# Performance work log

Measured on AMD Instinct MI355X. Metric: run time of the kernel, lower is better.

Reference implementation:

```python
"""Hybrid bidirectional encoder trunk: DEPTH layers of parallel head-group token mixing
(differential attention | LongNet dilated sliding-window attention | 2-D neighbourhood attention)
followed by a gated conv-MLP, every sub-layer adaLN-modulated by a per-sequence vector c.

Inputs:  x (BATCH, SEQ, D_MODEL) float32, c (BATCH, D_MODEL) float32, plus per-layer parameters.
Output:  (BATCH, SEQ, D_MODEL) float32.
"""
import math
import jax, jax.numpy as jnp
from jax import lax
import numpy as np

D_MODEL = 1024
BATCH = 2
SEQ = 16384
DEPTH = 2

HEAD_DIM = 64
MIX_WIDTH = D_MODEL
N_HEADS_TOTAL = MIX_WIDTH // HEAD_DIM
N_HEADS_DIFF = N_HEADS_TOTAL // 4
N_HEADS_DIL = (N_HEADS_TOTAL - N_HEADS_DIFF) // 2
N_HEADS_NA = N_HEADS_TOTAL - N_HEADS_DIFF - N_HEADS_DIL
DIFF_QK_DIM = HEAD_DIM // 2
DIL_PATTERNS = ((128, 1), (512, 4), (2048, 16))
GRID_W = 64
NA_KH = 8
NA_KW = 16
D_FF = 2816
CONV_W = 3
ROPE_THETA = 10000.0
Q_BLOCK = 128
EPS = 1e-6
NEG = -1e30


def rms_norm(x, g):
    xf = x.astype(jnp.float32)
    y = xf * lax.rsqrt(jnp.mean(xf * xf, axis=-1, keepdims=True) + EPS)
    return y.astype(x.dtype) * g


def rope(x, pos):
    half = x.shape[-1] // 2
    inv = ROPE_THETA ** (-jnp.arange(half, dtype=jnp.float32) / half)
    ang = pos[..., None] * inv
    cos, sin = jnp.cos(ang), jnp.sin(ang)
    x1 = x[..., :half].astype(jnp.float32)
    x2 = x[..., half:].astype(jnp.float32)
    return jnp.concatenate([x1 * cos - x2 * sin, x2 * cos + x1 * sin], axis=-1).astype(x.dtype)


def diff_attention(q, k, v, diff_lambda, subln_g, layer_idx):
    B, H, S, _, DQK = q.shape
    DH = v.shape[-1]
    lam_init = 0.8 - 0.6 * math.exp(-0.3 * layer_idx)
    lq1, lk1, lq2, lk2 = diff_lambda[0], diff_lambda[1], diff_lambda[2], diff_lambda[3]
    lam = (jnp.exp(jnp.sum(lq1 * lk1).astype(jnp.float32))
           - jnp.exp(jnp.sum(lq2 * lk2).astype(jnp.float32)) + lam_init)
    scale = DQK ** -0.5
    n_blk = S // Q_BLOCK
    qb = q.reshape(B, H, n_blk, Q_BLOCK, 2, DQK).transpose(2, 0, 1, 3, 4, 5)

    def block(qi):
        s = jnp.einsum('bhqmd,bhkmd->bhmqk', qi, k).astype(jnp.float32) * scale
        p = jax.nn.softmax(s, axis=-1)
        a = p[:, :, 0] - lam * p[:, :, 1]
        return jnp.einsum('bhqk,bhkd->bhqd', a.astype(v.dtype), v)

    o = lax.map(block, qb)
    o = o.transpose(1, 2, 0, 3, 4).reshape(B, H, S, DH)
    return rms_norm(o, subln_g) * (1.0 - lam_init)


def banded_window_attention(q, k, v, r):
    lead = q.shape[:-2]
    L, DH = q.shape[-2:]
    n = -(-L // r)
    padl = [(0, 0)] * len(lead)
    qb = jnp.pad(q, padl + [(0, n * r - L), (0, 0)]).reshape(*lead, n, r, DH)

    def key_blocks(t):
        tp = jnp.pad(t, padl + [(r, (n + 1) * r - L), (0, 0)]).reshape(*lead, n + 2, r, DH)
        return jnp.concatenate([tp[..., :-2, :, :], tp[..., 1:-1, :, :], tp[..., 2:, :, :]], axis=-2)

    kb, vb = key_blocks(k), key_blocks(v)
    qi = jnp.arange(r)[:, None]
    kj = jnp.arange(3 * r)[None, :]
    key_pos = jnp.arange(n)[:, None, None] * r - r + kj
    mask = (kj >= qi) & (kj <= qi + 2 * r) & (key_pos >= 0) & (key_pos < L)
    s = jnp.einsum('...nqd,...nkd->...nqk', qb, kb).astype(jnp.float32) * (DH ** -0.5)
    s = jnp.where(mask, s, NEG)
    m = jnp.max(s, axis=-1, keepdims=True)
    p = jnp.exp(s - m)
    den = jnp.sum(p, axis=-1)
    o = jnp.einsum('...nqk,...nkd->...nqd', (p / den[..., None]).astype(v.dtype), vb)
    lse = m[..., 0] + jnp.log(den)
    return o.reshape(*lead, n * r, DH)[..., :L, :], lse.reshape(*lead, n * r)[..., :L]


def dilated_attention(q, k, v):
    B, H, S, DH = q.shape
    outs, lses = [], []
    for window, dil in DIL_PATTERNS:
        r = window // (2 * dil)
        L = S // dil

        def split(t):
            return t.reshape(B, H, L, dil, DH).transpose(0, 1, 3, 2, 4)

        o, lse = banded_window_attention(split(q), split(k), split(v), r)
        outs.append(o.transpose(0, 1, 3, 2, 4).reshape(B, H, S, DH))
        lses.append(lse.transpose(0, 1, 3, 2).reshape(B, H, S))
    w = jax.nn.softmax(jnp.stack(lses, axis=0), axis=0)
    out = jnp.sum(w[..., None] * jnp.stack(outs, axis=0).astype(jnp.float32), axis=0)
    return out.astype(q.dtype)


def neighborhood_attention(q, k, v, rpb):
    B, H, S, DH = q.shape
    rows = S // GRID_W
    kh = min(NA_KH, rows)
    kw = NA_KW
    qg = q.reshape(B, H, rows, GRID_W, DH)
    kg = k.reshape(B, H, rows, GRID_W, DH)
    vg = v.reshape(B, H, rows, GRID_W, DH)
    r = jnp.arange(rows)
    row_start = jnp.clip(r - kh // 2, 0, rows - kh)
    key_rows = row_start[:, None] + jnp.arange(kh)[None, :]
    kr = kg[:, :, key_rows]
    vr = vg[:, :, key_rows]
    col = jnp.arange(GRID_W)
    col_start = jnp.clip(col - kw // 2, 0, GRID_W - kw)
    col_mask = (col[None, :] >= col_start[:, None]) & (col[None, :] < col_start[:, None] + kw)
    dr = key_rows - r[:, None] + (NA_KH - 1)
    dc = jnp.clip(col[None, :] - col[:, None], -(kw - 1), kw - 1) + (NA_KW - 1)
    bias = rpb[:, dr[:, None, :, None], dc[None, :, None, :]]
    s = jnp.einsum('bhrqd,bhrjkd->bhrqjk', qg, kr).astype(jnp.float32) * (DH ** -0.5)
    s = s + bias[None].astype(jnp.float32)
    s = jnp.where(col_mask[:, None, :], s, NEG)
    p = jax.nn.softmax(s.reshape(B, H, rows, GRID_W, kh * GRID_W), axis=-1)
    o = jnp.einsum('bhrqn,bhrnd->bhrqd', p.astype(v.dtype), vr.reshape(B, H, rows, kh * GRID_W, DH))
    return o.reshape(B, H, S, DH)


def hybrid_mixer(h, w_in, diff_lambda, diff_subln, na_rpb, w_out, layer_idx):
    B, S, _ = h.shape
    proj = h @ w_in
    wa, wb, wc = N_HEADS_DIFF * HEAD_DIM, N_HEADS_DIL * HEAD_DIM, N_HEADS_NA * HEAD_DIM
    offs = np.cumsum([wa, wa, wa, wb, wb, wb, wc, wc, wc])[:-1].tolist()
    qa, ka, va, qb, kb, vb, qc, kc, vc = jnp.split(proj, offs, axis=-1)
    pos = jnp.arange(S, dtype=jnp.float32)

    def heads(t, n_h):
        return t.reshape(B, S, n_h, HEAD_DIM).transpose(0, 2, 1, 3)

    def diff_heads(t):
        return t.reshape(B, S, N_HEADS_DIFF, 2, DIFF_QK_DIM).transpose(0, 2, 1, 3, 4)

    def merge(o):
        return o.transpose(0, 2, 1, 3).reshape(B, S, -1)

    o_a = diff_attention(rope(diff_heads(qa), pos[:, None]), rope(diff_heads(ka), pos[:, None]),
                         heads(va, N_HEADS_DIFF), diff_lambda, diff_subln, layer_idx)
    o_b = dilated_attention(rope(heads(qb, N_HEADS_DIL), pos), rope(heads(kb, N_HEADS_DIL), pos),
                            heads(vb, N_HEADS_DIL))
    o_c = neighborhood_attention(heads(qc, N_HEADS_NA), heads(kc, N_HEADS_NA), heads(vc, N_HEADS_NA), na_rpb)
    o = jnp.concatenate([merge(o_a), merge(o_b), merge(o_c)], axis=-1)
    return o @ w_out


def conv_glu_ffn(h, w_up, conv_w, conv_b, w_down):
    S = h.shape[1]
    g, u = jnp.split(h @ w_up, 2, axis=-1)
    pad = CONV_W // 2
    gp = jnp.pad(g, ((0, 0), (pad, pad), (0, 0)))
    gc = conv_b
    for j in range(CONV_W):
        gc = gc + gp[:, j:j + S] * conv_w[j]
    return (jax.nn.silu(gc) * u) @ w_down


def setup_inputs(seed: int = 0) -> dict:
    key = jax.random.key(seed)
    ks = jax.random.split(key, 16)
    D = D_MODEL

    def nrm(k, shape, s):
        return jax.random.normal(k, shape, jnp.float32) * s

    return {
        "x": nrm(ks[0], (BATCH, SEQ, D), 1.0),
        "c": nrm(ks[1], (BATCH, D), 1.0),
        "w_ada": nrm(ks[2], (DEPTH, D, 6 * D), 0.5 * D ** -0.5),
        "b_ada": nrm(ks[3], (DEPTH, 6 * D), 0.02),
        "g_attn": 1.0 + nrm(ks[4], (DEPTH, D), 0.02),
        "w_in": nrm(ks[5], (DEPTH, D, 3 * MIX_WIDTH), D ** -0.5),
        "diff_lambda": nrm(ks[6], (DEPTH, 4, DIFF_QK_DIM), 0.1),
        "diff_subln": 1.0 + nrm(ks[7], (DEPTH, HEAD_DIM), 0.02),
        "na_rpb": nrm(ks[8], (DEPTH, N_HEADS_NA, 2 * NA_KH - 1, 2 * NA_KW - 1), 0.1),
        "w_out": nrm(ks[9], (DEPTH, MIX_WIDTH, D), MIX_WIDTH ** -0.5),
        "g_ffn": 1.0 + nrm(ks[10], (DEPTH, D), 0.02),
        "w_up": nrm(ks[11], (DEPTH, D, 2 * D_FF), D ** -0.5),
        "conv_w": nrm(ks[12], (DEPTH, CONV_W, D_FF), CONV_W ** -0.5),
        "conv_b": nrm(ks[13], (DEPTH, D_FF), 0.02),
        "w_down": nrm(ks[14], (DEPTH, D_FF, D), D_FF ** -0.5),
        "g_final": 1.0 + nrm(ks[15], (D,), 0.02),
    }


def reference(x, c, w_ada, b_ada, g_attn, w_in, diff_lambda, diff_subln, na_rpb, w_out,
              g_ffn, w_up, conv_w, conv_b, w_down, g_final):
    for l in range(DEPTH):
        mod = jax.nn.silu(c) @ w_ada[l] + b_ada[l]
        sh_a, sc_a, gt_a, sh_f, sc_f, gt_f = [m[:, None, :] for m in jnp.split(mod, 6, axis=-1)]
        h = rms_norm(x, g_attn[l]) * (1.0 + sc_a) + sh_a
        x = x + gt_a * hybrid_mixer(h, w_in[l], diff_lambda[l], diff_subln[l], na_rpb[l], w_out[l], l)
        h = rms_norm(x, g_ffn[l]) * (1.0 + sc_f) + sh_f
        x = x + gt_f * conv_glu_ffn(h, w_up[l], conv_w[l], conv_b[l], w_down[l])
    return rms_norm(x, g_final)
```

## Files before the change

kernel.hip:

```cpp
#include <hip/hip_runtime.h>
#include <hip/hip_cooperative_groups.h>
#include <cstdio>
#include <cstring>
#include <type_traits>
namespace cg = cooperative_groups;

#ifndef COOP
#define COOP 1
#endif

#define DI __device__ __forceinline__
#define LAS __attribute__((address_space(3)))
typedef unsigned short u16;
using bf16x8 = __attribute__((ext_vector_type(8))) short;
using s16x4  = __attribute__((ext_vector_type(4))) short;
using f32x16 = __attribute__((ext_vector_type(16))) float;
using f32x4  = __attribute__((ext_vector_type(4))) float;
typedef int v8i_t __attribute__((ext_vector_type(8)));
typedef __bf16 bf2_t __attribute__((ext_vector_type(2)));
typedef float f2_t __attribute__((ext_vector_type(2)));
#define MFMA32(a, b, c) __builtin_amdgcn_mfma_f32_32x32x16_bf16((a), (b), (c), 0, 0, 0)

constexpr int S = 16384, NTOK = 32768, DFF = 2816, NPROJ = 3072;
constexpr int NTHR = 512, NWAVE = 8;
// ... 200 lines not shown
        *(float4*)(fout + (size_t)row * 1024 + col) = y;
      }
    }
  }
}

namespace pg8 {
constexpr int BM = 256, BK = 64, HALF = 128, HTB = HALF * BK * 2, NXCD = 8, WGM = 8;
DI int lds_byte(int r, int c) { const int st = (r >> 4) * 2 + (c >> 5), rr = r & 15, cc = c & 31, ob = rr * 64 + cc * 2; return st * 1024 + (ob ^ (((ob >> 9) & 1) << 5)); }
DI void stage_rc(int b, int& R, int& C) { const int st = b / 1024, sb = b % 1024, swz = sb ^ (((sb >> 9) & 1) << 5); R = (st >> 1) * 16 + swz / 64; C = (st & 1) * 32 + (swz % 64) / 2; }
struct Unit { int pm, pn; };
struct StaticOrder {
  int nM, nN, nwg, G, c;
  DI void init(int nM_, int nN_, int G_, int c_) { nM = nM_; nN = nN_; nwg = nM * nN; G = G_; c = c_; }
  DI bool next(int i, Unit& u) const {
    const long L = (long)i * G + c; if (L >= nwg) return false;
    int wgid = (int)L; { const int q = nwg / NXCD, r = nwg % NXCD, xcd = wgid % NXCD, off = wgid / NXCD; wgid = (xcd < r ? xcd * (q + 1) : r * (q + 1) + (xcd - r) * q) + off; }
    const int nig = WGM * nN, gid = wgid / nig, fm = gid * WGM, gsz = (nM - fm) < WGM ? (nM - fm) : WGM;
    u.pm = fm + ((wgid % nig) % gsz); u.pn = (wgid % nig) / gsz; return true;
  }
};
struct AMapPlain { static constexpr int HALF_ROWS = 128; static DI int row(int R) { return R; } static DI long tile_row0(int pm) { return (long)pm * 256; } };
struct AMapHalo  { static constexpr int HALF_ROWS = 124; static DI int row(int R) { return 62 * (R >> 6) + (R & 63); } static DI long tile_row0(int pm) { const int b = pm / 67, ti = pm % 67; return (long)b * S + 248 * ti - 1; } };

template <class AMap, class Epi>
DI void gemm_phase(LAS unsigned char* lds, const u16* Aptr, const u16* Btptr, int K, const StaticOrder& SO, const Epi& E) {
  const int tid = otid(), wid = __builtin_amdgcn_readfirstlane(tid >> 6), lane = tid & 63, wr = wid >> 2, wc = wid & 3, fr = lane & 15, fq = lane >> 4;
  const int nt = K / BK;
  unsigned voffA[2], voffB[2];
#pragma unroll
  for (int i = 0; i < 2; ++i) { int R, C; stage_rc(tid * 16 + i * 8192, R, C);
    voffA[i] = (unsigned)(AMap::row(R) * K + C) * 2u; voffB[i] = (unsigned)(R * K + C) * 2u; }
  const size_t kstep = (size_t)(BK * 2);
  const size_t hstepA = (size_t)AMap::HALF_ROWS * K * 2, hstepB = (size_t)HALF * K * 2;
  const size_t tstepB = 2 * hstepB;
  const size_t rowB = (size_t)K * 2;
  const unsigned ldsw = (unsigned)wid * 1024u;
  const int aoff = lds_byte(wr * 64 + fr, fq * 8), boff = lds_byte(wc * 32 + fr, fq * 8);
#define PG8_SA(b, h) (((b) * 2 + (h)) * HTB)
#define PG8_SB(b, h) ((4 + (b) * 2 + (h)) * HTB)
#define PG8_STAGE(bufoff, gbase, voff) do { _Pragma("unroll") for (int _i = 0; _i < 2; ++_i) \
        __builtin_amdgcn_global_load_lds((const unsigned*)((const char*)(gbase) + (voff)[_i]), (LAS unsigned*)(lds + (bufoff) + ldsw + _i * 8192), 16, 0, 0); } while (0)
#define PG8_LDA(dst, b, h) do { _Pragma("unroll") for (int m = 0; m < 4; ++m) _Pragma("unroll") for (int k = 0; k < 2; ++k) dst[m][k] = *(const LAS bf16x8*)(lds + PG8_SA(b, h) + aoff + m * 2048 + k * 1024); } while (0)
#define PG8_LDB(dst, b, h) do { _Pragma("unroll") for (int n = 0; n < 2; ++n) _Pragma("unroll") for (int k = 0; k < 2; ++k) dst[n][k] = *(const LAS bf16x8*)(lds + PG8_SB(b, h) + boff + n * 2048 + k * 1024); } while (0)
#define PG8_MMA(ai, bj, At, Bt) do { __builtin_amdgcn_s_setprio(1); _Pragma("unroll") for (int m = 0; m < 4; ++m) _Pragma("unroll") for (int n = 0; n < 2; ++n) _Pragma("unroll") for (int k = 0; k < 2; ++k) \
        acc[ai][bj][m][n] = __builtin_amdgcn_mfma_f32_16x16x32_bf16(Bt[n][k], At[m][k], acc[ai][bj][m][n], 0, 0, 0); __builtin_amdgcn_s_setprio(0); } while (0)
#define PG8_WAIT_V(n) asm volatile("s_waitcnt vmcnt(" #n ")" ::: "memory")
#define PG8_WAIT_L(n) asm volatile("s_waitcnt lgkmcnt(" #n ")" ::: "memory")
#define PG8_BAR __builtin_amdgcn_s_barrier()
#define PG8_SCHED __builtin_amdgcn_sched_barrier(0)
  Unit cur, nxt; int ui = 0;
  if (!SO.next(0, cur)) return;
  f32x4 acc[2][2][4][2];
#pragma unroll
  for (int a = 0; a < 2; ++a)
#pragma unroll
    for (int b = 0; b < 2; ++b)
#pragma unroll
      for (int m = 0; m < 4; ++m)
#pragma unroll
        for (int n = 0; n < 2; ++n) acc[a][b][m][n] = (f32x4){0.f, 0.f, 0.f, 0.f};
  bf16x8 At[4][2], B0[2][2], B1[2][2];
  const char* cA = (const char*)Aptr + AMap::tile_row0(cur.pm) * (long)rowB; const char* cB = (const char*)Btptr + (size_t)cur.pn * tstepB;
  PG8_STAGE(PG8_SB(0, 0), cB, voffB); PG8_STAGE(PG8_SA(0, 0), cA, voffA); PG8_STAGE(PG8_SB(0, 1), cB + hstepB, voffB); PG8_STAGE(PG8_SA(0, 1), cA + hstepA, voffA);
  if (wr == 1) PG8_BAR;
  PG8_WAIT_V(4); PG8_BAR;
  PG8_STAGE(PG8_SB(1, 0), cB + kstep, voffB); PG8_STAGE(PG8_SA(1, 0), cA + kstep, voffA); PG8_STAGE(PG8_SB(1, 1), cB + hstepB + kstep, voffB);
  PG8_WAIT_V(6); PG8_BAR;
  for (;;) {
    const bool has_next = SO.next(ui + 1, nxt);
    const char* nA = has_next ? (const char*)Aptr + AMap::tile_row0(nxt.pm) * (long)rowB : cA; const char* nB = has_next ? (const char*)Btptr + (size_t)nxt.pn * tstepB : cB;
    for (int t = 0; t < nt; t += 2) {
      const bool last = (t == nt - 2);
      const char* a1 = cA + (size_t)(t + 1) * kstep;
      const char* a2 = last ? nA : cA + (size_t)(t + 2) * kstep; const char* b2 = last ? nB : cB + (size_t)(t + 2) * kstep;
      const char* a3 = a2 + kstep; const char* b3 = b2 + kstep;
      PG8_LDB(B0, 0, 0); PG8_SCHED; PG8_LDA(At, 0, 0); PG8_STAGE(PG8_SA(1, 1), a1 + hstepA, voffA);
      PG8_WAIT_L(8); PG8_BAR; PG8_WAIT_L(0); PG8_MMA(0, 0, At, B0); PG8_BAR; PG8_SCHED;
      PG8_LDB(B1, 0, 1); PG8_STAGE(PG8_SB(0, 0), b2, voffB);
      PG8_BAR; PG8_WAIT_L(0); PG8_MMA(0, 1, At, B1); PG8_BAR;
      PG8_LDA(At, 0, 1); PG8_STAGE(PG8_SA(0, 0), a2, voffA);
      PG8_BAR; PG8_WAIT_L(0); PG8_MMA(1, 0, At, B0); PG8_BAR; PG8_SCHED;
      PG8_STAGE(PG8_SB(0, 1), b2 + hstepB, voffB);
      PG8_WAIT_V(6); PG8_BAR; PG8_MMA(1, 1, At, B1); PG8_BAR;
      PG8_LDB(B0, 1, 0); PG8_SCHED; PG8_LDA(At, 1, 0); PG8_STAGE(PG8_SA(0, 1), a2 + hstepA, voffA);
      PG8_WAIT_L(8); PG8_BAR; PG8_WAIT_L(0); PG8_MMA(0, 0, At, B0); PG8_BAR; PG8_SCHED;
      PG8_LDB(B1, 1, 1); PG8_STAGE(PG8_SB(1, 0), b3, voffB);
      PG8_BAR; PG8_WAIT_L(0); PG8_MMA(0, 1, At, B1); PG8_BAR;
      PG8_LDA(At, 1, 1); PG8_STAGE(PG8_SA(1, 0), a3, voffA);
      PG8_BAR; PG8_WAIT_L(0); PG8_MMA(1, 0, At, B0); PG8_BAR; PG8_SCHED;
      PG8_STAGE(PG8_SB(1, 1), b3 + hstepB, voffB);
      PG8_WAIT_V(6); PG8_BAR; PG8_MMA(1, 1, At, B1); PG8_BAR;
    }
    E(acc, cur, wr, wc, fr, fq);
    if (!has_next) break;
#pragma unroll
    for (int a = 0; a < 2; ++a)
#pragma unroll
      for (int b = 0; b < 2; ++b)
#pragma unroll
        for (int m = 0; m < 4; ++m)
#pragma unroll
          for (int n = 0; n < 2; ++n) acc[a][b][m][n] = (f32x4){0.f, 0.f, 0.f, 0.f};
    cur = nxt; cA = nA; cB = nB; ++ui;
  }
  PG8_WAIT_V(0);
  if (wr == 0) PG8_BAR;
  PG8_BAR;
#undef PG8_SA
#undef PG8_SB
#undef PG8_STAGE
#undef PG8_LDA
#undef PG8_LDB
#undef PG8_MMA
#undef PG8_WAIT_V
#undef PG8_WAIT_L
#undef PG8_BAR
#undef PG8_SCHED
}
}

DI void sincos_big(float ang, float& sn, float& cs) {
  const float c_hi = 1.591549367e-01f, c_lo = 6.420638243e-09f;
  const float rh = ang * c_hi;
  const float e = __builtin_fmaf(ang, c_hi, -rh);
  const float fr = rh - floorf(rh);
  const float rev = fr + (e + ang * c_lo);
  sn = __builtin_amdgcn_sinf(rev);
  cs = __builtin_amdgcn_cosf(rev);
}

struct EpiProj {
  u16* proj; unsigned char* vt8;
  DI void operator()(const f32x4 (&acc)[2][2][4][2], const pg8::Unit& u, int wr, int wc, int fr, int fq) const {
    const f32x4 i16 = *(const f32x4*)(ROPE_INV16 + 4 * fq);
    const f32x4 i32v = *(const f32x4*)(ROPE_INV32 + 16 * (wc & 1) + 4 * fq);
#pragma unroll
    for (int bj = 0; bj < 2; ++bj) {
      const int gcol0 = u.pn * 256 + bj * 128 + wc * 32;
      int mode; float scale = 1.f;
      if (gcol0 < 256) { mode = 1; scale = QSCALE_DIFF; }
      else if (gcol0 < 512) { mode = 1; }
      else if (gcol0 < 768) { mode = 0; }
      else if (gcol0 < 1152) { mode = 2; scale = QSCALE_64; }
      else if (gcol0 < 1536) { mode = 2; }
      else if (gcol0 < 1920) { mode = 0; }
      else if (gcol0 < 2304) { mode = 0; scale = QSCALE_64; }
      else { mode = 0; }
      f32x4 invv;
#pragma unroll
      for (int e = 0; e < 4; ++e) invv[e] = (mode == 1) ? i16[e] : i32v[e];
      int c1, c2;
      if (mode == 2) { const int hb = gcol0 & ~63, g = wc & 1; c1 = hb + 16 * g + 4 * fq; c2 = c1 + 32; }
      else { c1 = gcol0 + 4 * fq; c2 = c1 + 16; }
#pragma unroll
      for (int ai = 0; ai < 2; ++ai)
#pragma unroll
        for (int m = 0; m < 4; ++m) {
          const int row = u.pm * 256 + ai * 128 + wr * 64 + m * 16 + fr;
          f32x4 x1 = acc[ai][bj][m][0], x2 = acc[ai][bj][m][1];
          if (mode != 0) {
            const float pos = (float)(row & (S - 1));
#pragma unroll
            for (int e = 0; e < 4; ++e) {
              const float ang = __fmul_rn(pos, invv[e]);
              float sn, cs; sincos_big(ang, sn, cs);
              const float y1 = x1[e] * cs - x2[e] * sn, y2 = x2[e] * cs + x1[e] * sn;
              x1[e] = y1; x2[e] = y2;
            }
          }
          u16* dp = proj + (size_t)row * NPROJ;
          *(uint2*)(dp + c1) = make_uint2(pack2(x1[0] * scale, x1[1] * scale), pack2(x1[2] * scale, x1[3] * scale));
          *(uint2*)(dp + c2) = make_uint2(pack2(x2[0] * scale, x2[1] * scale), pack2(x2[2] * scale, x2[3] * scale));
          if (gcol0 >= 512 && gcol0 < 768) {
            const int hd = (gcol0 - 512) >> 6, d0 = (gcol0 & 63) + 4 * fq;
            unsigned char* vp = vt8 + ((size_t)((row >> 14) * 4 + hd) * 64 + d0) * S + (row & (S - 1));
            const int w1a = __builtin_amdgcn_cvt_pk_fp8_f32(x1[0], x1[1], 0, false), w1b = __builtin_amdgcn_cvt_pk_fp8_f32(x1[2], x1[3], 0, false);
            const int w2a = __builtin_amdgcn_cvt_pk_fp8_f32(x2[0], x2[1], 0, false), w2b = __builtin_amdgcn_cvt_pk_fp8_f32(x2[2], x2[3], 0, false);
            vp[0] = (unsigned char)(w1a & 0xff); vp[(size_t)S] = (unsigned char)((w1a >> 8) & 0xff); vp[(size_t)2 * S] = (unsigned char)(w1b & 0xff); vp[(size_t)3 * S] = (unsigned char)((w1b >> 8) & 0xff);
            unsigned char* vq = vp + (size_t)16 * S;
            vq[0] = (unsigned char)(w2a & 0xff); vq[(size_t)S] = (unsigned char)((w2a >> 8) & 0xff); vq[(size_t)2 * S] = (unsigned char)(w2b & 0xff); vq[(size_t)3 * S] = (unsigned char)((w2b >> 8) & 0xff);
          }
        }
    }
  }
};

struct EpiResid {
  const float* xold; float* xnew; const float* gate;
  DI void operator()(const f32x4 (&acc)[2][2][4][2], const pg8::Unit& u, int wr, int wc, int fr, int fq) const {
    const int b = (u.pm * 256) >> 14;
    const int col0 = u.pn * 256 + wc * 32 + 4 * fq;
    f32x4 gv[2][2];
#pragma unroll
    for (int bj = 0; bj < 2; ++bj)
#pragma unroll
      for (int n = 0; n < 2; ++n) gv[bj][n] = *(const f32x4*)(gate + b * 6144 + col0 + bj * 128 + n * 16);
#pragma unroll
    for (int ai = 0; ai < 2; ++ai)
#pragma unroll
      for (int m = 0; m < 4; ++m) {
        const size_t off = (size_t)(u.pm * 256 + ai * 128 + wr * 64 + m * 16 + fr) * 1024 + col0;
        f32x4 xo[2][2];
#pragma unroll
        for (int bj = 0; bj < 2; ++bj)
#pragma unroll
          for (int n = 0; n < 2; ++n) xo[bj][n] = *(const f32x4*)(xold + off + bj * 128 + n * 16);
#pragma unroll
        for (int bj = 0; bj < 2; ++bj)
#pragma unroll
          for (int n = 0; n < 2; ++n) *(f32x4*)(xnew + off + bj * 128 + n * 16) = xo[bj][n] + gv[bj][n] * acc[ai][bj][m][n];
        asm volatile("" ::: "memory");
      }
  }
};

DI float dpp_ror1(float v)  { return __builtin_bit_cast(float, __builtin_amdgcn_update_dpp(0, __builtin_bit_cast(int, v), 0x121, 0xf, 0xf, false)); }
DI float dpp_ror15(float v) { return __builtin_bit_cast(float, __builtin_amdgcn_update_dpp(0, __builtin_bit_cast(int, v), 0x12F, 0xf, 0xf, false)); }
struct EpiUp {
  u16* act; const float* cw; const float* cb;
  DI void operator()(const f32x4 (&acc)[2][2][4][2], const pg8::Unit& u, int wr, int wc, int fr, int fq) const {
    const int b = u.pm / 67, ti = u.pm % 67;
#pragma unroll
    for (int n = 0; n < 2; ++n) {
      const int col = u.pn * 128 + wc * 32 + n * 16 + 4 * fq;
      const f32x4 w0 = *(const f32x4*)(cw + col), w1 = *(const f32x4*)(cw + DFF + col), w2 = *(const f32x4*)(cw + 2 * DFF + col), bb = *(const f32x4*)(cb + col);
#pragma unroll
      for (int ai = 0; ai < 2; ++ai) {
        const int tokb = 248 * ti - 1 + 62 * (2 * ai + wr);
        f32x4 g[4];
        if (tokb >= 0 && tokb + 63 < S) {
#pragma unroll
          for (int m = 0; m < 4; ++m) g[m] = acc[ai][0][m][n];
        } else {
#pragma unroll
          for (int m = 0; m < 4; ++m) {
            const int tok = tokb + 16 * m + fr;
            const bool ok = (tok >= 0) && (tok < S);
#pragma unroll
            for (int e = 0; e < 4; ++e) g[m][e] = ok ? acc[ai][0][m][n][e] : 0.f;
          }
        }
#pragma unroll
        for (int m = 0; m < 4; ++m) {
          const int q = 16 * m + fr, tok = tokb + q;
          f32x4 r;
#pragma unroll
          for (int e = 0; e < 4; ++e) {
            const float srcm = (fr == 15 && m > 0) ? g[m > 0 ? m - 1 : 0][e] : g[m][e];
            const float srcp = (fr == 0 && m < 3) ? g[m < 3 ? m + 1 : 3][e] : g[m][e];
            const float gm = dpp_ror1(srcm), gp = dpp_ror15(srcp);
            const float cv = bb[e] + w0[e] * gm + w1[e] * g[m][e] + w2[e] * gp;
            r[e] = cv * __builtin_amdgcn_rcpf(1.f + exp2_hw(-LOG2E * cv)) * acc[ai][1][m][n][e];
          }
          if (q >= 1 && q <= 62 && tok < S)
            *(uint2*)(act + (size_t)(b * S + tok) * DFF + col) = make_uint2(pack2(r[0], r[1]), pack2(r[2], r[3]));
        }
      }
    }
  }
};

constexpr int VROW = 96;
constexpr int VT_WAVE = 64 * VROW;
DI bf16x8 v_frag_tr(const u16* Vb, int kb0, int mb, int sp, int lane) {
  const int i16 = lane & 15, q = i16 >> 2, pp = i16 & 3, blk = (lane >> 4) & 1, hh = lane >> 5;
  const u16* a0 = Vb + (kb0 + 16 * sp + 4 * hh + q) * VROW + (mb * 2 + blk) * 16 + 4 * pp;
  const s16x4 lo = __builtin_amdgcn_ds_read_tr16_b64_v4i16((LAS s16x4*)a0);
  const s16x4 hi = __builtin_amdgcn_ds_read_tr16_b64_v4i16((LAS s16x4*)(a0 + 8 * VROW));
  return __builtin_shufflevector(lo, hi, 0, 1, 2, 3, 4, 5, 6, 7);
}

DI void local_softmax_step(float (&sv)[2][16], float& m_run, float& l_run, f32x16 (&O)[2], bf16x8 (&pk)[2][2]) {
  float tmax = NEGBIG;
#pragma unroll
  for (int h2 = 0; h2 < 2; ++h2)
#pragma unroll
    for (int i = 0; i < 16; ++i) tmax = fmaxf(tmax, sv[h2][i]);
  tmax = fmaxf(tmax, __shfl_xor(tmax, 32));
  const float m_new = fmaxf(m_run, tmax);
  if (__builtin_amdgcn_ballot_w64(m_new > m_run) != 0ull) {
    const float alpha = exp2_hw(m_run - m_new);
    m_run = m_new; l_run *= alpha;
#pragma unroll
    for (int mb = 0; mb < 2; ++mb)
#pragma unroll
      for (int i = 0; i < 16; ++i) O[mb][i] *= alpha;
  }
#pragma unroll
  for (int h2 = 0; h2 < 2; ++h2)
#pragma unroll
    for (int sp = 0; sp < 2; ++sp) {
      unsigned q4[4];
#pragma unroll
      for (int q = 0; q < 4; ++q) {
        const float s0 = sv[h2][8 * sp + 2 * q], s1 = sv[h2][8 * sp + 2 * q + 1];
        const float p0 = exp2_hw(s0 - m_run), p1 = exp2_hw(s1 - m_run);
        l_run += p0; l_run += p1;
        q4[q] = pack2(p0, p1);
      }
      pk[h2][sp] = __builtin_bit_cast(bf16x8, make_uint4(q4[0], q4[1], q4[2], q4[3]));
    }
}
DI void local_store_out(const f32x16 (&O)[2], float l_run, u16* op, int hh) {
  const float l = l_run + __shfl_xor(l_run, 32);
  const float il = 1.f / l;
#pragma unroll
  for (int mb = 0; mb < 2; ++mb)
#pragma unroll
    for (int g = 0; g < 4; ++g) {
      const int d = mb * 32 + 8 * g + 4 * hh;
      *(uint2*)(op + d) = make_uint2(pack2(O[mb][4 * g] * il, O[mb][4 * g + 1] * il), pack2(O[mb][4 * g + 2] * il, O[mb][4 * g + 3] * il));
    }
}

constexpr int KS_STRIDE = 72;
constexpr int KS_BUF = 64 * KS_STRIDE, VS_BUF = 64 * VROW;
DI void swin_attn_item(KP p, int item, u16* sm) {
  const int tid = otid(), lane = tid & 63, w = __builtin_amdgcn_readfirstlane(tid >> 6), r = lane & 31, hh = lane >> 5;
  u16* Ks = sm; u16* Vs = sm + 2 * KS_BUF;
  const int bhp = item >> 6, sub = item & 63;
  const int pat = bhp % 3, bh = bhp / 3, head = bh % 6, b = bh / 6;
  const int sh = 2 * pat, L = S >> sh;
  const int cls = sub >> (6 - sh), pb = sub & ((64 >> sh) - 1);
  const int P = pb * 256;
  const int qp = P + 32 * w + r, tq = cls + (qp << sh);
  const u16* prow = p.proj + (size_t)b * S * NPROJ;
  bf16x8 qf[4];
#pragma unroll
  for (int s = 0; s < 4; ++s) qf[s] = *(const bf16x8*)(prow + (size_t)tq * NPROJ + 768 + head * 64 + s * 16 + 8 * hh);
  f32x16 O[2];
#pragma unroll
  for (int mb = 0; mb < 2; ++mb)
#pragma unroll
    for (int i = 0; i < 16; ++i) O[mb][i] = 0.f;
  float m_run = -1e20f, l_run = 0.f;
  const int key0 = tid >> 3, ch = tid & 7;
  const u16* kg = prow + 1152 + head * 64 + ch * 8;
  auto gk = [&](int j) __attribute__((always_inline)) -> const u16* {
    int kp = P - 64 + 64 * j + key0; kp = kp < 0 ? 0 : (kp > L - 1 ? L - 1 : kp);
    return kg + (size_t)(cls + (kp << sh)) * NPROJ;
  };
  const uint4 k0 = *(const uint4*)gk(0), v0 = *(const uint4*)(gk(0) + 384), k1 = *(const uint4*)gk(1), v1 = *(const uint4*)(gk(1) + 384);
  const uint4 k2 = *(const uint4*)gk(2), v2 = *(const uint4*)(gk(2) + 384), k3 = *(const uint4*)gk(3), v3 = *(const uint4*)(gk(3) + 384);
  const uint4 k4 = *(const uint4*)gk(4), v4 = *(const uint4*)(gk(4) + 384), k5 = *(const uint4*)gk(5), v5 = *(const uint4*)(gk(5) + 384);
  auto lstore = [&](int buf, const uint4& kr, const uint4& vr) __attribute__((always_inline)) {
    *(uint4*)(Ks + buf * KS_BUF + key0 * KS_STRIDE + ch * 8) = kr;
    *(uint4*)(Vs + buf * VS_BUF + key0 * VROW + ch * 8) = vr;
  };
  lstore(0, k0, v0);
  __syncthreads();
  const int jlo = w >> 1;
#pragma unroll
  for (int j = 0; j < 6; ++j) {
    const int buf = j & 1;
    if (j >= jlo && j <= jlo + 2) {
      f32x16 Sc[2];
#pragma unroll
      for (int i = 0; i < 16; ++i) { Sc[0][i] = 0.f; Sc[1][i] = 0.f; }
#pragma unroll
      for (int s = 0; s < 4; ++s)
#pragma unroll
        for (int h2 = 0; h2 < 2; ++h2) {
          const bf16x8 kf = *(const bf16x8*)(Ks + buf * KS_BUF + (h2 * 32 + r) * KS_STRIDE + s * 16 + 8 * hh);
          Sc[h2] = MFMA32(kf, qf[s], Sc[h2]);
        }
      const int dbase = (64 * j - 32 * w) + 4 * hh - r;
      const int kbase = P - 64 + 64 * j + 4 * hh;
      float sv[2][16];
#pragma unroll
      for (int h2 = 0; h2 < 2; ++h2)
#pragma unroll
        for (int i = 0; i < 16; ++i) {
          const int c = h2 * 32 + (i & 3) + 8 * (i >> 2);
          const bool valid = ((unsigned)(dbase + c) <= 128u) && ((unsigned)(kbase + c) < (unsigned)L);
          sv[h2][i] = valid ? Sc[h2][i] : NEGBIG;
        }
      bf16x8 pk[2][2];
      local_softmax_step(sv, m_run, l_run, O, pk);
#pragma unroll
      for (int h2 = 0; h2 < 2; ++h2)
#pragma unroll
        for (int sp = 0; sp < 2; ++sp)
#pragma unroll
          for (int mb = 0; mb < 2; ++mb) {
            const bf16x8 vf = v_frag_tr(Vs + buf * VS_BUF, h2 * 32, mb, sp, lane);
            O[mb] = MFMA32(vf, pk[h2][sp], O[mb]);
          }
    }
    if (j == 0) lstore(1, k1, v1);
    if (j == 1) lstore(0, k2, v2);
    if (j == 2) lstore(1, k3, v3);
    if (j == 3) lstore(0, k4, v4);
    if (j == 4) lstore(1, k5, v5);
    __syncthreads();
  }
  const size_t orow = (size_t)pat * NTOK + (size_t)b * S + tq;
  const float l = l_run + __shfl_xor(l_run, 32);
  if (hh == 0) p.lse[orow * 6 + head] = m_run + __log2f(l);
  local_store_out(O, l_run, p.odil + orow * 384 + head * 64, hh);
}

DI void combine_dil(KP p) {
  const int tid = otid();
  for (int tc = blockIdx.x; tc < 256; tc += gridDim.x) {
#pragma unroll 1
    for (int idx = tid; idx < 128 * 48; idx += NTHR) {
      const int tok = tc * 128 + idx / 48, c8 = idx % 48, head = c8 >> 3;
      float ls[3], wgt[3];
#pragma unroll
      for (int q = 0; q < 3; ++q) ls[q] = p.lse[((size_t)q * NTOK + tok) * 6 + head];
      const float mx = fmaxf(ls[0], fmaxf(ls[1], ls[2]));
      float sum = 0.f;
#pragma unroll
      for (int q = 0; q < 3; ++q) { wgt[q] = exp2_hw(ls[q] - mx); sum += wgt[q]; }
      const float isum = 1.f / sum;
      float acc[8];
#pragma unroll
      for (int e = 0; e < 8; ++e) acc[e] = 0.f;
#pragma unroll
      for (int q = 0; q < 3; ++q) {
        const uint4 v = *(const uint4*)(p.odil + ((size_t)q * NTOK + tok) * 384 + c8 * 8);
        const float wq = wgt[q] * isum;
        acc[0] += wq * bflo(v.x); acc[1] += wq * bfhi(v.x); acc[2] += wq * bflo(v.y); acc[3] += wq * bfhi(v.y);
        acc[4] += wq * bflo(v.z); acc[5] += wq * bfhi(v.z); acc[6] += wq * bflo(v.w); acc[7] += wq * bfhi(v.w);
      }
      *(uint4*)(p.o + (size_t)tok * 1024 + 256 + c8 * 8) = make_uint4(pack2(acc[0], acc[1]), pack2(acc[2], acc[3]), pack2(acc[4], acc[5]), pack2(acc[6], acc[7]));
    }
  }
}

constexpr int RPB_PAD = 48, RPB_LDS = 15 * 31 + 2 * RPB_PAD;
DI void na_attn_item(KP p, int layer, int item, u16* sm) {
  const int tid = otid(), lane = tid & 63, w = __builtin_amdgcn_readfirstlane(tid >> 6), r = lane & 31, hh = lane >> 5;
  u16* Ks = sm; u16* Vs = sm + 2 * KS_BUF;
  const int b = item / (6 * 64), rem = item % (6 * 64), head = rem / 64, g = rem % 64;
  const int rr = 4 * g + (w >> 1), half = w & 1;
  const int tq = rr * 64 + half * 32 + r, qc = half * 32 + r;
  auto rstart = [](int x) { int v = x - 4; return v < 0 ? 0 : (v > 248 ? 248 : v); };
  const int my_rs = rstart(rr), rs_lo = rstart(4 * g), rs_hi = rstart(4 * g + 3) + 7;
  const u16* prow = p.proj + (size_t)b * S * NPROJ;
  const float* rpb = p.na_rpb + ((size_t)layer * 6 + head) * 15 * 31;
  bf16x8 qf[4];
#pragma unroll
  for (int s = 0; s < 4; ++s) qf[s] = *(const bf16x8*)(prow + (size_t)tq * NPROJ + 1920 + head * 64 + s * 16 + 8 * hh);
  int cs = qc - 8; cs = cs < 0 ? 0 : (cs > 48 ? 48 : cs);
  float* rtab = (float*)(sm + 2 * KS_BUF + 2 * VS_BUF);
  for (int i = tid; i < RPB_LDS; i += NTHR) { const int j = i - RPB_PAD; rtab[i] = (j >= 0 && j < 15 * 31) ? rpb[j] * LOG2E : 0.f; }
  const int vbase = 4 * hh - cs;
  f32x16 O[2];
#pragma unroll
  for (int mb = 0; mb < 2; ++mb)
#pragma unroll
    for (int i = 0; i < 16; ++i) O[mb][i] = 0.f;
  float m_run = -1e20f, l_run = 0.f;
  uint4 kr, vr, kr2, vr2, kr3, vr3;
  const int key0 = tid >> 3, ch = tid & 7;
  const u16* kg = prow + (size_t)key0 * NPROJ + 2304 + head * 64 + ch * 8;
  auto gload = [&](int krow, uint4& kd, uint4& vd) __attribute__((always_inline)) {
    const u16* src = kg + (size_t)((krow > 255 ? 255 : krow) * 64) * NPROJ;
    kd = *(const uint4*)src; vd = *(const uint4*)(src + 384);
  };
  auto lstore = [&](int buf) __attribute__((always_inline)) {
    *(uint4*)(Ks + buf * KS_BUF + key0 * KS_STRIDE + ch * 8) = kr;
    *(uint4*)(Vs + buf * VS_BUF + key0 * VROW + ch * 8) = vr;
  };
  gload(rs_lo, kr, vr); lstore(0);
  gload(rs_lo + 1, kr, vr); gload(rs_lo + 2, kr2, vr2);
  __syncthreads();
  for (int krow = rs_lo; krow <= rs_hi; ++krow) {
    const int buf = (krow - rs_lo) & 1;
    gload(krow + 3, kr3, vr3);
    if (krow >= my_rs && krow < my_rs + 8) {
      f32x16 Sc[2];
#pragma unroll
      for (int i = 0; i < 16; ++i) { Sc[0][i] = 0.f; Sc[1][i] = 0.f; }
#pragma unroll
      for (int s = 0; s < 4; ++s)
#pragma unroll
        for (int h2 = 0; h2 < 2; ++h2) {
          const bf16x8 kf = *(const bf16x8*)(Ks + buf * KS_BUF + (h2 * 32 + r) * KS_STRIDE + s * 16 + 8 * hh);
          Sc[h2] = MFMA32(kf, qf[s], Sc[h2]);
        }
      const float* rowp = rtab + RPB_PAD + (krow - rr + 7) * 31 + 15 + 4 * hh - qc;
      float sv[2][16];
#pragma unroll
      for (int h2 = 0; h2 < 2; ++h2)
#pragma unroll
        for (int i = 0; i < 16; ++i) {
          const int c = h2 * 32 + (i & 3) + 8 * (i >> 2);
          const bool valid = (unsigned)(vbase + c) < 16u;
          sv[h2][i] = valid ? (Sc[h2][i] + rowp[c]) : NEGBIG;
        }
      bf16x8 pk[2][2];
      local_softmax_step(sv, m_run, l_run, O, pk);
#pragma unroll
      for (int h2 = 0; h2 < 2; ++h2)
#pragma unroll
        for (int sp = 0; sp < 2; ++sp)
#pragma unroll
          for (int mb = 0; mb < 2; ++mb) {
            const bf16x8 vf = v_frag_tr(Vs + buf * VS_BUF, h2 * 32, mb, sp, lane);
            O[mb] = MFMA32(vf, pk[h2][sp], O[mb]);
          }
    }
    lstore(buf ^ 1);
    kr = kr2; vr = vr2; kr2 = kr3; vr2 = vr3;
    __syncthreads();
  }
  local_store_out(O, l_run, p.o + (size_t)(b * S + tq) * 1024 + 640 + head * 64, hh);
}

DI void kmax_item(KP p, int layer, int kidx) {
  const int tid = otid(); const int gid = kidx * NTHR + tid;
  const int row = gid >> 2, head = gid & 3, b = row >> 14;
  const uint4* kp = (const uint4*)(p.proj + (size_t)row * NPROJ + 256 + head * 64);
  float n0 = 0.f, n1 = 0.f;
#pragma unroll
  for (int c = 0; c < 8; ++c) {
    const uint4 v = kp[c];
    const unsigned e[4] = {v.x, v.y, v.z, v.w};
    float s = 0.f;
#pragma unroll
    for (int q = 0; q < 4; ++q) { const float a = bflo(e[q]), bq = bfhi(e[q]); s += a * a + bq * bq; }
    if (c >= 4) n1 += s; else n0 += s;
  }
#pragma unroll
  for (int o = 4; o <= 32; o <<= 1) { n0 = fmaxf(n0, __shfl_xor(n0, o)); n1 = fmaxf(n1, __shfl_xor(n1, o)); }
  if ((tid & 63) < 4) {
    unsigned* km = p.kmax + layer * 16 + (b * 4 + head) * 2;
    atomicMax(km, __float_as_uint(n0)); atomicMax(km + 1, __float_as_uint(n1));
  }
}

DI void phase_local(KP p, int layer, u16* sm) {
  constexpr int N_DIL = 2304, N_NA = 768, N_KM = 256;
  for (int it = blockIdx.x; it < N_DIL + N_NA + N_KM; it += gridDim.x) {
    __syncthreads();
    if (it < N_DIL) swin_attn_item(p, it, sm);
    else if (it < N_DIL + N_NA) na_attn_item(p, layer, it - N_DIL, sm);
    else kmax_item(p, layer, it - N_DIL - N_NA);
  }
}

constexpr int VL_STRIDE = 80;
constexpr int VL_BUF = 64 * VL_STRIDE;
DI void phase_diff(KP p, int layer, u16* sm) {
  combine_dil(p);
  const int tid = otid(), lane = tid & 63, w = __builtin_amdgcn_readfirstlane(tid >> 6), r = lane & 31, hh = lane >> 5;
  u16* Ks = sm; unsigned char* Vl = (unsigned char*)(sm + 2 * KS_BUF);
  float lam;
  {
    const float* dl = p.diff_lambda + layer * 128;
    float a = 0.f, c2 = 0.f;
    if (lane < 32) { a = dl[lane] * dl[32 + lane]; c2 = dl[64 + lane] * dl[96 + lane]; }
    a = wave_sum(a); c2 = wave_sum(c2);
    lam = __expf(a) - __expf(c2) + p.lam_init[layer];
  }
  const float lam_init = p.lam_init[layer];
  const float* sg = p.diff_subln + layer * 64;
  for (int it = blockIdx.x; it < 512; it += gridDim.x) {
    const int bh = it >> 6, qb = it & 63, b = bh >> 2, head = bh & 3;
    const u16* prow = p.proj + (size_t)b * S * NPROJ;
    const int tq = qb * 256 + w * 32 + r;
    bf16x8 qf[2][2];
    float qn[2];
#pragma unroll
    for (int m = 0; m < 2; ++m) {
      qn[m] = 0.f;
#pragma unroll
      for (int s = 0; s < 2; ++s) {
        qf[m][s] = *(const bf16x8*)(prow + (size_t)tq * NPROJ + head * 64 + m * 32 + s * 16 + 8 * hh);
#pragma unroll
        for (int j = 0; j < 8; ++j) { const float v = bf2f((u16)qf[m][s][j]); qn[m] += v * v; }
      }
      qn[m] += __shfl_xor(qn[m], 32);
    }
    float mbnd[2];
#pragma unroll
    for (int m = 0; m < 2; ++m) {
      const float km = __uint_as_float(p.kmax[layer * 16 + bh * 2 + m]);
      mbnd[m] = fmaxf(sqrtf(qn[m] * km) - 15.f, 0.f);
    }
    const bool noshift = __builtin_amdgcn_ballot_w64(mbnd[0] == 0.f && mbnd[1] == 0.f) == ~0ull;
    f32x16 O[2][2];
#pragma unroll
    for (int m = 0; m < 2; ++m)
#pragma unroll
      for (int mb = 0; mb < 2; ++mb)
#pragma unroll
        for (int i = 0; i < 16; ++i) O[m][mb][i] = 0.f;
    f32x16 L[2];
#pragma unroll
    for (int m = 0; m < 2; ++m)
#pragma unroll
      for (int i = 0; i < 16; ++i) L[m][i] = 0.f;
    v8i_t ones8;
#pragma unroll
    for (int v = 0; v < 8; ++v) ones8[v] = 0x38383838;
    uint4 kr, kr2, kr3; uint2 vr, vr2, vr3;
    const int key0 = tid >> 3, ch = tid & 7;
    const u16* kg = prow + (size_t)key0 * NPROJ + 256 + head * 64 + ch * 8;
    const unsigned char* vg = p.vt8 + ((size_t)bh * 64 + key0) * S + ch * 8;
    auto gload = [&](int kt, uint4& kd, uint2& vd) __attribute__((always_inline)) {
      kd = *(const uint4*)(kg + (size_t)((kt & 255) * 64) * NPROJ);
      vd = *(const uint2*)(vg + (kt & 255) * 64);
    };
    auto lstore = [&](int buf) __attribute__((always_inline)) {
      *(uint4*)(Ks + buf * KS_BUF + key0 * KS_STRIDE + ch * 8) = kr;
      unsigned char* vd = Vl + buf * VL_BUF + key0 * VL_STRIDE + 4 * ch;
      *(unsigned*)vd = vr.x; *(unsigned*)(vd + 32) = vr.y;
    };
    gload(0, kr, vr); lstore(0);
    gload(1, kr, vr); gload(2, kr2, vr2);
    __syncthreads();
    if (w >= 4) __builtin_amdgcn_s_setprio(1);
    auto tile_loop = [&](auto shifted) __attribute__((always_inline)) {
      constexpr bool SH = decltype(shifted)::value;
      for (int kt = 0; kt < 256; ++kt) {
        const int buf = kt & 1;
        gload(kt + 3, kr3, vr3);
        f32x16 Sc[2][2];
#pragma unroll
        for (int sub = 0; sub < 2; ++sub)
#pragma unroll
          for (int m = 0; m < 2; ++m) {
#pragma unroll
            for (int i = 0; i < 16; ++i) Sc[sub][m][i] = 0.f;
#pragma unroll
            for (int s = 0; s < 2; ++s) {
              const bf16x8 kf = *(const bf16x8*)(Ks + buf * KS_BUF + (sub * 32 + r) * KS_STRIDE + m * 32 + s * 16 + 8 * hh);
              Sc[sub][m] = MFMA32(kf, qf[m][s], Sc[sub][m]);
            }
          }
        v8i_t pf[2];
#pragma unroll
        for (int sub = 0; sub < 2; ++sub)
#pragma unroll
          for (int m = 0; m < 2; ++m)
#pragma unroll
            for (int g = 0; g < 4; ++g) {
              float pv[4];
#pragma unroll
              for (int e = 0; e < 4; ++e) pv[e] = exp2_hw(SH ? (Sc[sub][m][4 * g + e] - mbnd[m]) : Sc[sub][m][4 * g + e]);
              int wd = __builtin_amdgcn_cvt_pk_bf8_f32(pv[0], pv[1], 0, false);
              wd = __builtin_amdgcn_cvt_pk_bf8_f32(pv[2], pv[3], wd, true);
              pf[m][4 * sub + g] = wd;
            }
#pragma unroll
        for (int mb = 0; mb < 2; ++mb) {
          const v8i_t vf = *(const v8i_t*)(Vl + buf * VL_BUF + (mb * 32 + r) * VL_STRIDE + 32 * hh);
          O[0][mb] = __builtin_amdgcn_mfma_scale_f32_32x32x64_f8f6f4(vf, pf[0], O[0][mb], 0, 1, 0, 0x7F7F7F7F, 0, 0x7F7F7F7F);
          O[1][mb] = __builtin_amdgcn_mfma_scale_f32_32x32x64_f8f6f4(vf, pf[1], O[1][mb], 0, 1, 0, 0x7F7F7F7F, 0, 0x7F7F7F7F);
        }
        L[0] = __builtin_amdgcn_mfma_scale_f32_32x32x64_f8f6f4(ones8, pf[0], L[0], 0, 1, 0, 0x7F7F7F7F, 0, 0x7F7F7F7F);
        L[1] = __builtin_amdgcn_mfma_scale_f32_32x32x64_f8f6f4(ones8, pf[1], L[1], 0, 1, 0, 0x7F7F7F7F, 0, 0x7F7F7F7F);
        lstore(buf ^ 1);
        kr = kr2; vr = vr2; kr2 = kr3; vr2 = vr3;
        __syncthreads();
      }
    };
    if (noshift) tile_loop(std::false_type{}); else tile_loop(std::true_type{});
    __builtin_amdgcn_s_setprio(0);
    const float l0 = L[0][0], l1 = L[1][0];
    const float i0 = 1.f / l0, i1 = lam / l1;
    float ss = 0.f;
#pragma unroll
    for (int mb = 0; mb < 2; ++mb)
#pragma unroll
      for (int i = 0; i < 16; ++i) { const float v = O[0][mb][i] * i0 - O[1][mb][i] * i1; O[0][mb][i] = v; ss += v * v; }
    ss += __shfl_xor(ss, 32);
    const float inv = rsqrtf(ss * (1.f / 64.f) + 1e-6f) * (1.f - lam_init);
    u16* op = p.o + (size_t)(b * S + tq) * 1024 + head * 64;
#pragma unroll
    for (int mb = 0; mb < 2; ++mb)
#pragma unroll
      for (int g = 0; g < 4; ++g) {
        const int d = mb * 32 + 8 * g + 4 * hh;
        const float4 g4 = *(const float4*)(sg + d);
        *(uint2*)(op + d) = make_uint2(pack2(O[0][mb][4 * g] * inv * g4.x, O[0][mb][4 * g + 1] * inv * g4.y),
                                       pack2(O[0][mb][4 * g + 2] * inv * g4.z, O[0][mb][4 * g + 3] * inv * g4.w));
      }
  }
}

DI void phase_proj(KP p, int layer, LAS unsigned char* lds) {
  pg8::StaticOrder so; so.init(128, 12, gridDim.x, blockIdx.x);
  EpiProj e; e.proj = p.proj; e.vt8 = p.vt8;
  pg8::gemm_phase<pg8::AMapPlain>(lds, p.h, p.wt_in + (size_t)layer * 3072 * 1024, 1024, so, e);
}
DI void phase_resid(const u16* A, int K, const u16* Bt, const float* xold, float* xnew, const float* gate, LAS unsigned char* lds) {
  pg8::StaticOrder so; so.init(128, 4, gridDim.x, blockIdx.x);
  EpiResid e; e.xold = xold; e.xnew = xnew; e.gate = gate;
  pg8::gemm_phase<pg8::AMapPlain>(lds, A, Bt, K, so, e);
}
DI void phase_up(KP p, int layer, LAS unsigned char* lds) {
  pg8::StaticOrder so; so.init(134, 22, gridDim.x, blockIdx.x);
  EpiUp e; e.act = p.act; e.cw = p.conv_w + (size_t)layer * 3 * DFF; e.cb = p.conv_b + (size_t)layer * DFF;
  pg8::gemm_phase<pg8::AMapHalo>(lds, p.h, p.wt_up + (size_t)layer * 5632 * 1024, 1024, so, e);
}

constexpr int N_PHASES = 18;

DI void run_phase(KP p, int ph, unsigned char* smraw) {
  u16* sm = (u16*)smraw;
  LAS unsigned char* lds = (LAS unsigned char*)smraw;
  if (ph == 0) { phase_prep(p, (float*)smraw); return; }
  if (ph == 17) { phase_norm<1>(p.out, p.g_final, nullptr, 0, 0, nullptr, p.out); return; }
  const int layer = (ph - 1) >> 3, sub = (ph - 1) & 7;
  const float* modl = p.mod + layer * 2 * 6144;
  const float* xcur = (layer == 0) ? p.x : p.out;
  switch (sub) {
    case 0: phase_norm<0>(xcur, p.g_attn + layer * 1024, modl, 0, 1024, p.h, nullptr); break;
    case 1: phase_proj(p, layer, lds); break;
    case 2: phase_local(p, layer, sm); break;
    case 3: phase_diff(p, layer, sm); break;
    case 4: phase_resid(p.o, 1024, p.wt_out + (size_t)layer * 1024 * 1024, xcur, p.out, modl + 2048, lds); break;
    case 5: phase_norm<0>(p.out, p.g_ffn + layer * 1024, modl, 3072, 4096, p.h, nullptr); break;
    case 6: phase_up(p, layer, lds); break;
    case 7: phase_resid(p.act, DFF, p.wt_down + (size_t)layer * 1024 * DFF, p.out, p.out, modl + 5120, lds); break;
  }
}

__global__ void __launch_bounds__(NTHR, 2) mega_kernel(Params p) {
  extern __shared__ __attribute__((aligned(16))) unsigned char smraw[];
#if COOP
  cg::grid_group grid = cg::this_grid();
  u16* sm = (u16*)smraw;
  LAS unsigned char* lds = (LAS unsigned char*)smraw;
  if (threadIdx.x == 0) *(uint4*)(smraw + LDS_BYTES) = make_uint4(0u, 0u, 0u, 0u);
  __syncthreads();
  const XcdBarrier xb = xcd_barrier_post(kp_fresh()->bar, (volatile LAS unsigned*)(smraw + LDS_BYTES));
  phase_prep(*kp_fresh(), (float*)smraw);
  grid.sync();
#pragma unroll 1
  for (int layer = 0; layer < 2; ++layer) {
    { KP q = *kp_fresh(); phase_norm<0>((layer == 0) ? q.x : q.out, q.g_attn + layer * 1024, q.mod + layer * 2 * 6144, 0, 1024, q.h, nullptr); } xcd_barrier(xb);
    phase_proj(*kp_fresh(), layer, lds); xcd_barrier(xb);
    phase_local(*kp_fresh(), layer, sm); xcd_barrier(xb);
    phase_diff(*kp_fresh(), layer, sm); xcd_barrier(xb);
    { KP q = *kp_fresh(); phase_resid(q.o, 1024, q.wt_out + (size_t)layer * 1024 * 1024, (layer == 0) ? q.x : q.out, q.out, q.mod + layer * 2 * 6144 + 2048, lds); } xcd_barrier(xb);
    { KP q = *kp_fresh(); phase_norm<0>(q.out, q.g_ffn + layer * 1024, q.mod + layer * 2 * 6144, 3072, 4096, q.h, nullptr); } xcd_barrier(xb);
    phase_up(*kp_fresh(), layer, lds); xcd_barrier(xb);
    { KP q = *kp_fresh(); phase_resid(q.act, DFF, q.wt_down + (size_t)layer * 1024 * DFF, q.out, q.out, q.mod + layer * 2 * 6144 + 5120, lds); } xcd_barrier(xb);
  }
  { KP q = *kp_fresh(); phase_norm<1>(q.out, q.g_final, nullptr, 0, 0, nullptr, q.out); }
#else
  { KP q = *kp_fresh(); for (int ph = q.ph_lo; ph < q.ph_hi; ++ph) run_phase(q, ph, smraw); }
#endif
}

extern "C" void kernel_launch(void* const* d_in, const int* in_sizes, int n_in, void* d_out, int out_size, void* d_ws, size_t ws_size, hipStream_t stream) {
  (void)in_sizes; (void)n_in; (void)out_size;
  Params p;
  memset(&p, 0, sizeof(p));
  p.x = (const float*)d_in[0]; p.c = (const float*)d_in[1]; p.w_ada = (const float*)d_in[2]; p.b_ada = (const float*)d_in[3];
  p.g_attn = (const float*)d_in[4]; p.w_in = (const float*)d_in[5]; p.diff_lambda = (const float*)d_in[6]; p.diff_subln = (const float*)d_in[7];
  p.na_rpb = (const float*)d_in[8]; p.w_out = (const float*)d_in[9]; p.g_ffn = (const float*)d_in[10]; p.w_up = (const float*)d_in[11];
  p.conv_w = (const float*)d_in[12]; p.conv_b = (const float*)d_in[13]; p.w_down = (const float*)d_in[14]; p.g_final = (const float*)d_in[15];
  p.out = (float*)d_out;
  char* ws = (char*)d_ws; size_t off = 0;
  auto take = [&](size_t bytes) { char* q = ws + off; off += (bytes + 255) & ~(size_t)255; return q; };
  p.wt_in = (u16*)take((size_t)2 * 3072 * 1024 * 2);
  p.wt_out = (u16*)take((size_t)2 * 1024 * 1024 * 2);
  p.wt_up = (u16*)take((size_t)2 * 5632 * 1024 * 2);
  p.wt_down = (u16*)take((size_t)2 * 1024 * 2816 * 2);
  p.mod = (float*)take((size_t)2 * 2 * 6144 * 4);
  p.kmax = (unsigned*)take(256);
  p.bar = (unsigned*)take((size_t)XCD_BAR_WORDS * 4);
  (void)take(4096);
  p.h = (u16*)take((size_t)NTOK * 1024 * 2);
  p.o = (u16*)take((size_t)NTOK * 1024 * 2);
  p.proj = (u16*)take((size_t)NTOK * NPROJ * 2);
  p.odil = (u16*)take((size_t)3 * NTOK * 384 * 2);
  p.lse = (float*)take((size_t)3 * NTOK * 6 * 4);
  p.vt8 = (unsigned char*)take((size_t)2 * 4 * 64 * S);
  p.act = p.proj;
  if (off > ws_size) { fprintf(stderr, "workspace too small: need %zu have %zu\n", off, ws_size); return; }
  p.lam_init[0] = 0.2f; p.lam_init[1] = 0.35550906759096934f;
  static int grid_blocks = 0;
  if (!grid_blocks) {
    int dev = 0, cus = 0, per_cu = 0;
    (void)hipGetDevice(&dev);
    (void)hipDeviceGetAttribute(&cus, hipDeviceAttributeMultiprocessorCount, dev);
    (void)hipFuncSetAttribute((const void*)mega_kernel, hipFuncAttributeMaxDynamicSharedMemorySize, LDS_BYTES + 16);
    (void)hipOccupancyMaxActiveBlocksPerMultiprocessor(&per_cu, mega_kernel, NTHR, LDS_BYTES + 16);
    if (per_cu > 1) per_cu = 1;
    if (per_cu < 1) per_cu = 1;
    grid_blocks = cus * per_cu;
  }
#if COOP
  p.ph_lo = 0; p.ph_hi = N_PHASES;
  (void)hipMemsetAsync(p.bar, 0, (size_t)XCD_BAR_WORDS * 4, stream);
  void* args[] = {&p};
  hipError_t e = hipLaunchCooperativeKernel((void*)mega_kernel, dim3(grid_blocks), dim3(NTHR), args, LDS_BYTES + 16, stream);
  if (e != hipSuccess) fprintf(stderr, "cooperative launch failed: %s (grid %d)\n", hipGetErrorString(e), grid_blocks);
#else
  for (int ph = 0; ph < N_PHASES; ++ph) {
    p.ph_lo = ph; p.ph_hi = ph + 1;
    hipLaunchKernelGGL(mega_kernel, dim3(grid_blocks), dim3(NTHR), LDS_BYTES + 16, stream, p);
  }
#endif
}
```

Baseline: 4.725 ms.

## Remap NA attention waves to 2x16 query tiles with a 32-key column window

Neighbourhood attention waves now each cover two grid rows by 16 columns of queries instead of one row by 32 columns. That lets each wave score only a 32-wide key column slice per key row instead of all 64 columns, halving QK and PV MFMA work plus the softmax work per key row. The trade-off is that each wave now walks 9 key rows (the union of two query rows' windows) and masks per-row validity, which adds some wasted iterations. The lane-to-query mapping and the masking logic become more intricate.

```diff
diff --git a/kernel.hip b/kernel.hip
--- a/kernel.hip
+++ b/kernel.hip
@@ -526,6 +526,32 @@
       pk[h2][sp] = __builtin_bit_cast(bf16x8, make_uint4(q4[0], q4[1], q4[2], q4[3]));
     }
 }
+DI void local_softmax_step1(float (&sv)[16], float& m_run, float& l_run, f32x16 (&O)[2], bf16x8 (&pk)[2]) {
+  float tmax = NEGBIG;
+#pragma unroll
+  for (int i = 0; i < 16; ++i) tmax = fmaxf(tmax, sv[i]);
+  tmax = fmaxf(tmax, __shfl_xor(tmax, 32));
+  const float m_new = fmaxf(m_run, tmax);
+  if (__builtin_amdgcn_ballot_w64(m_new > m_run) != 0ull) {
+    const float alpha = exp2_hw(m_run - m_new);
+    m_run = m_new; l_run *= alpha;
+#pragma unroll
+    for (int mb = 0; mb < 2; ++mb)
+#pragma unroll
+      for (int i = 0; i < 16; ++i) O[mb][i] *= alpha;
+  }
+#pragma unroll
+  for (int sp = 0; sp < 2; ++sp) {
+    unsigned q4[4];
+#pragma unroll
+    for (int q = 0; q < 4; ++q) {
+      const float p0 = exp2_hw(sv[8 * sp + 2 * q] - m_run), p1 = exp2_hw(sv[8 * sp + 2 * q + 1] - m_run);
+      l_run += p0; l_run += p1;
+      q4[q] = pack2(p0, p1);
+    }
+    pk[sp] = __builtin_bit_cast(bf16x8, make_uint4(q4[0], q4[1], q4[2], q4[3]));
+  }
+}
 DI void local_store_out(const f32x16 (&O)[2], float l_run, u16* op, int hh) {
   const float l = l_run + __shfl_xor(l_run, 32);
   const float il = 1.f / l;
@@ -659,10 +685,13 @@
   const int tid = otid(), lane = tid & 63, w = __builtin_amdgcn_readfirstlane(tid >> 6), r = lane & 31, hh = lane >> 5;
   u16* Ks = sm; u16* Vs = sm + 2 * KS_BUF;
   const int b = item / (6 * 64), rem = item % (6 * 64), head = rem / 64, g = rem % 64;
-  const int rr = 4 * g + (w >> 1), half = w & 1;
-  const int tq = rr * 64 + half * 32 + r, qc = half * 32 + r;
   auto rstart = [](int x) { int v = x - 4; return v < 0 ? 0 : (v > 248 ? 248 : v); };
-  const int my_rs = rstart(rr), rs_lo = rstart(4 * g), rs_hi = rstart(4 * g + 3) + 7;
+  const int qra = 4 * g + 2 * (w >> 2), cgp = w & 3;
+  const int qr = qra + (r >> 4), qc = 16 * cgp + (r & 15), tq = qr * 64 + qc;
+  int kc0 = 16 * cgp - 8; kc0 = kc0 < 0 ? 0 : (kc0 > 32 ? 32 : kc0);
+  const int wlo = rstart(qra), whi = rstart(qra + 1) + 8;
+  const int rs_q = rstart(qr);
+  const int rs_lo = rstart(4 * g), rs_hi = rstart(4 * g + 3) + 7;
   const u16* prow = p.proj + (size_t)b * S * NPROJ;
   const float* rpb = p.na_rpb + ((size_t)layer * 6 + head) * 15 * 31;
   bf16x8 qf[4];
@@ -671,7 +700,7 @@
   int cs = qc - 8; cs = cs < 0 ? 0 : (cs > 48 ? 48 : cs);
   float* rtab = (float*)(sm + 2 * KS_BUF + 2 * VS_BUF);
   for (int i = tid; i < RPB_LDS; i += NTHR) { const int j = i - RPB_PAD; rtab[i] = (j >= 0 && j < 15 * 31) ? rpb[j] * LOG2E : 0.f; }
-  const int vbase = 4 * hh - cs;
+  const int vbase = kc0 + 4 * hh - cs;
   f32x16 O[2];
 #pragma unroll
   for (int mb = 0; mb < 2; ++mb)
@@ -695,38 +724,33 @@
   for (int krow = rs_lo; krow <= rs_hi; ++krow) {
     const int buf = (krow - rs_lo) & 1;
     gload(krow + 3, kr3, vr3);
-    if (krow >= my_rs && krow < my_rs + 8) {
-      f32x16 Sc[2];
-#pragma unroll
-      for (int i = 0; i < 16; ++i) { Sc[0][i] = 0.f; Sc[1][i] = 0.f; }
-#pragma unroll
-      for (int s = 0; s < 4; ++s)
-#pragma unroll
-        for (int h2 = 0; h2 < 2; ++h2) {
-          const bf16x8 kf = *(const bf16x8*)(Ks + buf * KS_BUF + (h2 * 32 + r) * KS_STRIDE + s * 16 + 8 * hh);
-          Sc[h2] = MFMA32(kf, qf[s], Sc[h2]);
+    if (krow >= wlo && krow < whi) {
+      f32x16 Sc;
+#pragma unroll
+      for (int i = 0; i < 16; ++i) Sc[i] = 0.f;
+#pragma unroll
+      for (int s = 0; s < 4; ++s) {
+        const bf16x8 kf = *(const bf16x8*)(Ks + buf * KS_BUF + (kc0 + r) * KS_STRIDE + s * 16 + 8 * hh);
+        Sc = MFMA32(kf, qf[s], Sc);
+      }
+      const float* rowp = rtab + RPB_PAD + (krow - qr + 7) * 31 + 15 + kc0 + 4 * hh - qc;
+      const bool rowok = (unsigned)(krow - rs_q) < 8u;
+      float sv[16];
+#pragma unroll
+      for (int i = 0; i < 16; ++i) {
+        const int c = (i & 3) + 8 * (i >> 2);
+        const bool valid = rowok && ((unsigned)(vbase + c) < 16u);
+        sv[i] = valid ? (Sc[i] + rowp[c]) : NEGBIG;
+      }
+      bf16x8 pk[2];
+      local_softmax_step1(sv, m_run, l_run, O, pk);
+#pragma unroll
+      for (int sp = 0; sp < 2; ++sp)
+#pragma unroll
+        for (int mb = 0; mb < 2; ++mb) {
+          const bf16x8 vf = v_frag_tr(Vs + buf * VS_BUF, kc0, mb, sp, lane);
+          O[mb] = MFMA32(vf, pk[sp], O[mb]);
         }
-      const float* rowp = rtab + RPB_PAD + (krow - rr + 7) * 31 + 15 + 4 * hh - qc;
-      float sv[2][16];
-#pragma unroll
-      for (int h2 = 0; h2 < 2; ++h2)
-#pragma unroll
-        for (int i = 0; i < 16; ++i) {
-          const int c = h2 * 32 + (i & 3) + 8 * (i >> 2);
-          const bool valid = (unsigned)(vbase + c) < 16u;
-          sv[h2][i] = valid ? (Sc[h2][i] + rowp[c]) : NEGBIG;
-        }
-      bf16x8 pk[2][2];
-      local_softmax_step(sv, m_run, l_run, O, pk);
-#pragma unroll
-      for (int h2 = 0; h2 < 2; ++h2)
-#pragma unroll
-        for (int sp = 0; sp < 2; ++sp)
-#pragma unroll
-          for (int mb = 0; mb < 2; ++mb) {
-            const bf16x8 vf = v_frag_tr(Vs + buf * VS_BUF, h2 * 32, mb, sp, lane);
-            O[mb] = MFMA32(vf, pk[h2][sp], O[mb]);
-          }
     }
     lstore(buf ^ 1);
     kr = kr2; vr = vr2; kr2 = kr3; vr2 = vr3;
```

Result: no change. 4.683 ms (-0.9%).
